# Kernel tuning notes

Measured on AMD Instinct MI355X. Metric: run time of the kernel, lower is better.

Reference implementation:

```python
import jax
import jax.numpy as jnp
from jax import lax

D_MODEL = 2048
BATCH = 2
SEQ = 16384
DEPTH = 2

N_A_LAYERS = DEPTH // 2
N_B_LAYERS = DEPTH - N_A_LAYERS
RMS_EPS = 1e-6

RET_HEADS = 8
RET_QK_DIM = D_MODEL // RET_HEADS
RET_V_DIM = 2 * RET_QK_DIM
RET_CHUNK = 128
ROPE_BASE = 10000.0
RET_PROJ = 2 * RET_HEADS * RET_QK_DIM + 2 * RET_HEADS * RET_V_DIM

NSA_Q_HEADS = 16
NSA_KV_HEADS = 4
NSA_GROUP = NSA_Q_HEADS // NSA_KV_HEADS
NSA_HEAD_DIM = 128
N_BRANCH = 3
CMP_BLOCK = 32
CMP_STRIDE = 16
CMP_HIDDEN = 256
SLC_BLOCK = 64
SLC_TOPK = 16
WIN = 512
NSA_Q_BLOCK = 64
CMP_RATIO = CMP_BLOCK // CMP_STRIDE
SLC_RATIO = SLC_BLOCK // CMP_STRIDE
NSA_Q_PROJ = NSA_Q_HEADS * NSA_HEAD_DIM + N_BRANCH * NSA_Q_HEADS
NSA_KV_PROJ = 2 * N_BRANCH * NSA_KV_HEADS * NSA_HEAD_DIM
NEG = -1e30
SEL_FORCE = 1e30

D_FF = 4096
CONV_W = 3


def rmsnorm(x, gain):
    xf = x.astype(jnp.float32)
    y = xf * lax.rsqrt(jnp.mean(xf * xf, axis=-1, keepdims=True) + RMS_EPS)
    return (y * gain.astype(jnp.float32)).astype(x.dtype)


def rotary(x, pos):
    half = x.shape[-1] // 2
    freqs = ROPE_BASE ** (-jnp.arange(half, dtype=jnp.float32) / half)
    ang = pos[:, None] * freqs[None, :]
    cos = jnp.cos(ang)[None, :, None, :]
    sin = jnp.sin(ang)[None, :, None, :]
    x1 = x[..., :half].astype(jnp.float32)
    x2 = x[..., half:].astype(jnp.float32)
    return jnp.concatenate([x1 * cos - x2 * sin, x1 * sin + x2 * cos], axis=-1).astype(x.dtype)


def retention(xn, w_in, gn_gain, w_out):
    B, S, _ = xn.shape
    H, dk, dv, C = RET_HEADS, RET_QK_DIM, RET_V_DIM, RET_CHUNK
    nC = S // C
    proj = xn @ w_in
    q, k, v, g = jnp.split(proj, [H * dk, 2 * H * dk, 2 * H * dk + H * dv], axis=-1)
    pos = jnp.arange(S, dtype=jnp.float32)
    q = rotary(q.reshape(B, S, H, dk), pos)
    k = rotary(k.reshape(B, S, H, dk), pos) * (dk ** -0.5)
    v = v.reshape(B, S, H, dv)

    def chunks(t):
        return t.reshape(B, nC, C, H, t.shape[-1]).transpose(0, 3, 1, 2, 4)

    qc, kc, vc = chunks(q), chunks(k), chunks(v)
    log_gamma = jnp.log(1.0 - 2.0 ** (-5.0 - jnp.arange(H, dtype=jnp.float32)))
    idx = jnp.arange(C, dtype=jnp.float32)
    diff = idx[:, None] - idx[None, :]
    decay_in = jnp.where(diff >= 0, jnp.exp(jnp.maximum(diff, 0.0)[None] * log_gamma[:, None, None]), 0.0)
    scores = jnp.einsum('bhnqd,bhnkd->bhnqk', qc, kc) * decay_in[None, :, None]
    inner = jnp.einsum('bhnqk,bhnke->bhnqe', scores, vc)

    q_decay = jnp.exp((idx[None, :] + 1.0) * log_gamma[:, None])
    k_decay = jnp.exp((C - 1.0 - idx[None, :]) * log_gamma[:, None])
    chunk_decay = jnp.exp(C * log_gamma)

    def step(state, inp):
        q_i, k_i, v_i = inp
        cross = jnp.einsum('bhqd,bhde->bhqe', q_i, state) * q_decay[None, :, :, None]
        state = state * chunk_decay[None, :, None, None] + jnp.einsum(
            'bhkd,bhke->bhde', k_i * k_decay[None, :, :, None], v_i)
        return state, cross

    state0 = jnp.zeros((B, H, dk, dv), jnp.float32)
    xs = (qc.transpose(2, 0, 1, 3, 4), kc.transpose(2, 0, 1, 3, 4), vc.transpose(2, 0, 1, 3, 4))
    _, cross = lax.scan(step, state0, xs)
    out = inner + cross.transpose(1, 2, 0, 3, 4)
    out = out.transpose(0, 2, 3, 1, 4).reshape(B, S, H, dv).astype(jnp.float32)
    mu = jnp.mean(out, axis=-1, keepdims=True)
    var = jnp.mean(jnp.square(out - mu), axis=-1, keepdims=True)
    out = ((out - mu) * lax.rsqrt(var + RMS_EPS)).reshape(B, S, H * dv) * gn_gain.astype(jnp.float32)
    y = jax.nn.silu(g.astype(jnp.float32)) * out
    return y.astype(xn.dtype) @ w_out


def conv_ffn(xn, w_in, conv_w, conv_b, w_out):
    S = xn.shape[1]
    u = xn @ w_in
    up = jnp.pad(u, ((0, 0), (CONV_W - 1, 0), (0, 0)))
    c = conv_b
    for tap in range(CONV_W):
        c = c + up[:, tap:tap + S] * conv_w[tap]
    a, b = jnp.split(c, 2, axis=-1)
    return (jax.nn.silu(a) * b) @ w_out


def compress_blocks(t, pe, w1, w2):
    B, S, H, d = t.shape
    n = S // CMP_STRIDE
    n_cmp = n - CMP_RATIO + 1
    ch = t.reshape(B, n, CMP_STRIDE, H, d)
    blocks = jnp.concatenate([ch[:, r:r + n_cmp] for r in range(CMP_RATIO)], axis=2)
    blocks = blocks + pe[None, None, :, None, :]
    blocks = blocks.transpose(0, 1, 3, 2, 4).reshape(B, n_cmp, H, CMP_BLOCK * d)
    return jax.nn.gelu(blocks @ w1) @ w2


def nsa_shared_kv(hn, w_kv, cmp_pe_k, cmp_w1_k, cmp_w2_k, cmp_pe_v, cmp_w1_v, cmp_w2_v):
    B, S, _ = hn.shape
    kv = (hn @ w_kv).reshape(B, S, 2 * N_BRANCH, NSA_KV_HEADS, NSA_HEAD_DIM)
    k_cmp = compress_blocks(kv[:, :, 0], cmp_pe_k, cmp_w1_k, cmp_w2_k)
    v_cmp = compress_blocks(kv[:, :, 1], cmp_pe_v, cmp_w1_v, cmp_w2_v)
    return (k_cmp, v_cmp, kv[:, :, 2], kv[:, :, 3], kv[:, :, 4], kv[:, :, 5])


def nsa_attention(xn, w_q, w_o, k_cmp, v_cmp, k_slc, v_slc, k_win, v_win):
    B, S, _ = xn.shape
    Hkv, G, d, Qb = NSA_KV_HEADS, NSA_GROUP, NSA_HEAD_DIM, NSA_Q_BLOCK
    proj = xn @ w_q
    q = proj[..., :NSA_Q_HEADS * d].reshape(B, S, Hkv, G, d) * (d ** -0.5)
    gates = jax.nn.sigmoid(proj[..., NSA_Q_HEADS * d:].astype(jnp.float32)).reshape(B, S, Hkv, G, N_BRANCH)
    n_cmp = k_cmp.shape[1]
    n_sel = S // SLC_BLOCK
    top_k = min(SLC_TOPK, n_sel)
    cmp_end = jnp.arange(n_cmp) * CMP_STRIDE + CMP_BLOCK - 1
    ks_blk = k_slc.reshape(B, n_sel, SLC_BLOCK, Hkv, d).transpose(0, 3, 1, 2, 4)
    vs_blk = v_slc.reshape(B, n_sel, SLC_BLOCK, Hkv, d).transpose(0, 3, 1, 2, 4)
    kw_pad = jnp.pad(k_win, ((0, 0), (WIN, 0), (0, 0), (0, 0)))
    vw_pad = jnp.pad(v_win, ((0, 0), (WIN, 0), (0, 0), (0, 0)))
    bi = jnp.arange(B)[:, None, None, None]
    hi = jnp.arange(Hkv)[None, None, :, None]
    j_sel = jnp.arange(n_sel)

    def block(start):
        qb = lax.dynamic_slice_in_dim(q, start, Qb, axis=1)
        gb = lax.dynamic_slice_in_dim(gates, start, Qb, axis=1)
        t = start + jnp.arange(Qb)
        s = jnp.einsum('bqhgd,bchd->bhgqc', qb, k_cmp).astype(jnp.float32)
        m_cmp = cmp_end[None, :] <= t[:, None]
        p_cmp = jax.nn.softmax(jnp.where(m_cmp, s, NEG), axis=-1) * m_cmp
        o_cmp = jnp.einsum('bhgqc,bchd->bqhgd', p_cmp.astype(v_cmp.dtype), v_cmp)
        imp = p_cmp.sum(axis=2)
        imp = jnp.pad(imp, ((0, 0), (0, 0), (0, 0), (CMP_RATIO - 1, CMP_RATIO - 1)))
        p_slc = imp[..., 0:SLC_RATIO * n_sel:SLC_RATIO]
        for r in range(1, SLC_RATIO + CMP_RATIO - 1):
            p_slc = p_slc + imp[..., r:r + SLC_RATIO * n_sel:SLC_RATIO]
        cur = t // SLC_BLOCK
        forced = (j_sel[None, :] == 0) | (j_sel[None, :] == cur[:, None]) | (j_sel[None, :] == cur[:, None] - 1)
        valid = j_sel[None, :] <= cur[:, None]
        sel_score = jnp.where(forced, SEL_FORCE, jnp.where(valid, p_slc, NEG))
        _, idx = lax.top_k(sel_score.transpose(0, 2, 1, 3), top_k)
        kg = ks_blk[bi, hi, idx].reshape(B, Qb, Hkv, top_k * SLC_BLOCK, d)
        vg = vs_blk[bi, hi, idx].reshape(B, Qb, Hkv, top_k * SLC_BLOCK, d)
        tok = (idx[..., None] * SLC_BLOCK + jnp.arange(SLC_BLOCK)).reshape(B, Qb, Hkv, top_k * SLC_BLOCK)
        m_slc = (tok <= t[None, :, None, None])[:, :, :, None, :]
        s = jnp.einsum('bqhgd,bqhkd->bqhgk', qb, kg).astype(jnp.float32)
        p = jax.nn.softmax(jnp.where(m_slc, s, NEG), axis=-1)
        o_slc = jnp.einsum('bqhgk,bqhkd->bqhgd', p.astype(vg.dtype), vg)
        kw = lax.dynamic_slice_in_dim(kw_pad, start, WIN + Qb, axis=1)
        vw = lax.dynamic_slice_in_dim(vw_pad, start, WIN + Qb, axis=1)
        pos = start - WIN + jnp.arange(WIN + Qb)
        m_win = (pos[None, :] <= t[:, None]) & (pos[None, :] > t[:, None] - WIN) & (pos[None, :] >= 0)
        s = jnp.einsum('bqhgd,bkhd->bhgqk', qb, kw).astype(jnp.float32)
        p = jax.nn.softmax(jnp.where(m_win, s, NEG), axis=-1)
        o_win = jnp.einsum('bhgqk,bkhd->bqhgd', p.astype(vw.dtype), vw)
        o = gb[..., 0:1] * o_cmp + gb[..., 1:2] * o_slc + gb[..., 2:3] * o_win
        return o.astype(xn.dtype)

    starts = jnp.arange(S // Qb) * Qb
    out = lax.map(block, starts)
    out = out.transpose(1, 0, 2, 3, 4, 5).reshape(B, S, NSA_Q_HEADS * d)
    return out @ w_o


def setup_inputs(seed: int = 0) -> dict:
    key = jax.random.key(seed)
    ks = jax.random.split(key, 24)
    f32 = jnp.float32
    d = NSA_HEAD_DIM

    def nrm(k, shape, scale):
        return jax.random.normal(k, shape, f32) * scale

    return {
        "x": nrm(ks[0], (BATCH, SEQ, D_MODEL), 1.0),
        "norm_mix_gain": 1.0 + nrm(ks[1], (DEPTH, D_MODEL), 0.02),
        "norm_ffn_gain": 1.0 + nrm(ks[2], (DEPTH, D_MODEL), 0.02),
# ... rest of the reference not shown
```

## Files before the change

kernel.hip:

```cpp
#include <hip/hip_runtime.h>
#include <hip/hip_cooperative_groups.h>
#include <cstdio>
namespace cg = cooperative_groups;

#ifndef MULTI
#define MULTI 0
#endif

#define LAS __attribute__((address_space(3)))
typedef unsigned short bf16_t;
typedef short bf16x8 __attribute__((ext_vector_type(8)));
typedef float f32x4 __attribute__((ext_vector_type(4)));
typedef unsigned u32x2 __attribute__((ext_vector_type(2)));
typedef unsigned u32x4 __attribute__((ext_vector_type(4)));

constexpr int S_ = 16384, D_ = 2048;
constexpr size_t MiB = 1048576;
constexpr size_t OFF_W_RIN = 0, OFF_W_ROUT = 48 * MiB, OFF_W_KV = 64 * MiB, OFF_W_C1K = 76 * MiB, OFF_W_C1V = 78 * MiB,
                 OFF_W_C2K = 80 * MiB, OFF_W_C2V = 80 * MiB + 131072, OFF_W_Q = 81 * MiB, OFF_W_O = 90 * MiB,
                 OFF_W_FIN = 98 * MiB  , OFF_W_FOUT = 162 * MiB  , OFF_ROPE = 194 * MiB, OFF_PEB = 210 * MiB, OFF_BAR = 210 * MiB + 65536,
                 OFF_XN = 211 * MiB, OFF_ACT = 275 * MiB;
constexpr size_t OFF_Q = OFF_ACT, OFF_K = OFF_ACT + 64 * MiB, OFF_KTD = OFF_ACT + 128 * MiB, OFF_VT = OFF_ACT + 192 * MiB,
                 OFF_ST = OFF_ACT + 320 * MiB, OFF_SD = OFF_ACT + 448 * MiB, OFF_Y = OFF_ACT + 512 * MiB, WS_NEED = OFF_ACT + 640 * MiB;
constexpr size_t OFF_U = OFF_ACT, OFF_AB = OFF_ACT + 256 * MiB;
constexpr size_t OFF_HN = OFF_ACT, OFF_KVTOK = OFF_ACT + 64 * MiB, OFF_KVT = OFF_ACT + 129 * MiB, OFF_QB = OFF_ACT + 161 * MiB,
                 OFF_GATES = OFF_ACT + 225 * MiB, OFF_H1 = OFF_ACT + 229 * MiB, OFF_KCMP = OFF_ACT + 233 * MiB, OFF_VCMPT = OFF_ACT + 234 * MiB,
                 OFF_ATT = OFF_ACT + 235 * MiB, OFF_OACC = OFF_ACT + 299 * MiB;

struct Params {
    const float* x; const float* norm_mix; const float* norm_ffn; const float* ret_w_in; const float* ret_gn; const float* ret_w_out;
    const float* kv_gain; const float* w_kv; const float* pe_k; const float* w1_k; const float* w2_k; const float* pe_v; const float* w1_v;
    const float* w2_v; const float* w_q; const float* w_o; const float* ffn_w_in; const float* ffn_conv_w; const float* ffn_conv_b;
    const float* ffn_w_out; const float* final_gain; float* out; unsigned char* ws;
};

typedef const __attribute__((address_space(4))) Params* CP;
__device__ __forceinline__ int ltid() { int t = threadIdx.x; asm volatile("" : "+v"(t)); return t; }
__device__ __forceinline__ unsigned pk_bf16(float lo, float hi) { unsigned r; asm("v_cvt_pk_bf16_f32 %0, %1, %2" : "=v"(r) : "v"(lo), "v"(hi)); return r; }
__device__ __forceinline__ float bflo(unsigned v) { return __uint_as_float(v << 16); }
__device__ __forceinline__ float bfhi(unsigned v) { return __uint_as_float(v & 0xffff0000u); }
__device__ __forceinline__ float fexp2(float x) { return __builtin_amdgcn_exp2f(x); }
__device__ __forceinline__ float frcp(float x) { return __builtin_amdgcn_rcpf(x); }
__device__ __forceinline__ float log2gamma(int h) { return log2f(1.0f - exp2f(-5.0f - (float)h)); }
__device__ __forceinline__ float sigmoidf_(float x) { return frcp(1.0f + fexp2(-1.4426950408889634f * x)); }

constexpr int HTB = 128 * 64 * 2;
__device__ __forceinline__ int lds_byte(int r, int c) { const int st = (r >> 4) * 2 + (c >> 5), rr = r & 15, cc = c & 31, ob = rr * 64 + cc * 2; return st * 1024 + (ob ^ (((ob >> 9) & 1) << 5)); }
__device__ __forceinline__ void stage_rc(int b, int& R, int& C) { const int st = b / 1024, sb = b % 1024, swz = sb ^ (((sb >> 9) & 1) << 5); R = (st >> 1) * 16 + swz / 64; C = (st & 1) * 32 + (swz % 64) / 2; }
__device__ __forceinline__ void tile_order(int L, int nM, int nN, int& pm, int& pn) {
    const int nwg = nM * nN; int wgid = L;
    { const int q = nwg / 8, r = nwg % 8, xcd = wgid % 8, off = wgid / 8; wgid = (xcd < r ? xcd * (q + 1) : r * (q + 1) + (xcd - r) * q) + off; }
    const int nig = 8 * nN, gid = wgid / nig, fm = gid * 8, gsz = (nM - fm) < 8 ? (nM - fm) : 8;
    pm = fm + ((wgid % nig) % gsz); pn = (wgid % nig) / gsz;
}
struct UInfo { const char* a; const char* b; int r0, c0, x0, x1; };
typedef f32x4 AccT[2][2][4][2];

template <class P>
__device__ __forceinline__ void gemm_phase(LAS unsigned char* lds, const P& pb, int cofs = 0) {
    const int tid = ltid(), wid = __builtin_amdgcn_readfirstlane(tid >> 6), lane = tid & 63, wr = wid >> 2, wc = wid & 3, fr = lane & 15, fq = lane >> 4;
    const int nt = pb.nt, G = gridDim.x, c = (int)blockIdx.x - cofs; const long nun = pb.nunits();
    if (c < 0 || c >= nun) return;
    unsigned voffA[2], voffB[2];
#pragma unroll
    for (int i = 0; i < 2; ++i) { int R, C; stage_rc(tid * 16 + i * 8192, R, C); voffA[i] = pb.rowA(R) + (unsigned)C * 2u; const int rho = R & 31; const int Rb = P::PERM ? ((R & ~31) + 8 * ((rho & 15) >> 2) + 4 * (rho >> 4) + (rho & 3)) : R; voffB[i] = (unsigned)Rb * pb.ldb + (unsigned)C * 2u; }
    const size_t hsA = pb.rowA(128), hsB = (size_t)128 * pb.ldb;
    const unsigned ldsw = (unsigned)wid * 1024u;
    const int aoff = lds_byte(wr * 64 + fr, fq * 8), boff = lds_byte(wc * 32 + fr, fq * 8);
// ... 72 lines not shown

#define EPI_ROWS for (int ai = 0; ai < 2; ++ai) for (int m = 0; m < 4; ++m)
#define EPI_COLS for (int bj = 0; bj < 2; ++bj) for (int n = 0; n < 2; ++n)
#define EPI_ROW (128 * ai + 64 * wr + 16 * m + fr)
#define EPI_COL (128 * bj + 32 * wc + 16 * n + 4 * fq)

template <class Epi> struct Prob2D {
    static constexpr bool PERM = Epi::PERM;
    const char* A; const char* B; unsigned lda, ldb; int nt, nM, nN; Epi e;
    __device__ __forceinline__ long nunits() const { return (long)nM * nN; }
    __device__ __forceinline__ unsigned rowA(int R) const { return (unsigned)R * lda; }
    __device__ __forceinline__ void unit(long L, UInfo& u) const { int pm, pn; tile_order((int)L, nM, nN, pm, pn); u.a = A + (size_t)pm * 256 * lda; u.b = B + (size_t)pn * 256 * ldb; u.r0 = pm * 256; u.c0 = pn * 256; u.x0 = 0; u.x1 = 0; }
    __device__ __forceinline__ size_t aK(int kt) const { return (size_t)kt * 128; }
    __device__ __forceinline__ size_t bK(int kt) const { return (size_t)kt * 128; }
    __device__ __forceinline__ void epi(const AccT& acc, const UInfo& u, int wr, int wc, int fr, int fq) const { e(acc, u, wr, wc, fr, fq); }
};
struct EpiStore { static constexpr bool PERM = true; bf16_t* O; size_t ldc;
    __device__ __forceinline__ void operator()(const AccT& acc, const UInfo& u, int wr, int wc, int fr, int fq) const {
#pragma unroll
        EPI_ROWS { bf16_t* rp = O + (size_t)(u.r0 + EPI_ROW) * ldc + u.c0;
#pragma unroll
            for (int bj = 0; bj < 2; ++bj) { const f32x4 v = acc[ai][bj][m][0], v2 = acc[ai][bj][m][1]; *(u32x4*)(rp + 128 * bj + 32 * wc + 8 * fq) = (u32x4){pk_bf16(v[0], v[1]), pk_bf16(v[2], v[3]), pk_bf16(v2[0], v2[1]), pk_bf16(v2[2], v2[3])}; } }
    } };
struct EpiRes { static constexpr bool PERM = false; const float* R; float* O;
    __device__ __forceinline__ void operator()(const AccT& acc, const UInfo& u, int wr, int wc, int fr, int fq) const {
#pragma unroll
        EPI_ROWS { const size_t ro = (size_t)(u.r0 + EPI_ROW) * 2048 + u.c0;
#pragma unroll
            EPI_COLS { const f32x4 r = *(const f32x4*)(R + ro + EPI_COL); *(f32x4*)(O + ro + EPI_COL) = r + acc[ai][bj][m][n]; } }
    } };
struct EpiGate { static constexpr bool PERM = true; bf16_t* Y;
    __device__ __forceinline__ void operator()(const AccT& acc, const UInfo& u, int wr, int wc, int fr, int fq) const {
#pragma unroll
        EPI_ROWS { bf16_t* rp = Y + (size_t)(u.r0 + EPI_ROW) * 4096 + u.c0;
#pragma unroll
            for (int bj = 0; bj < 2; ++bj) { const f32x4 g = acc[ai][bj][m][0], h = acc[ai][bj][m][1]; bf16_t* cp = rp + 128 * bj + 32 * wc + 8 * fq; const u32x4 y = *(const u32x4*)cp;
                const float o0 = g[0] * sigmoidf_(g[0]) * bflo(y[0]), o1 = g[1] * sigmoidf_(g[1]) * bfhi(y[0]), o2 = g[2] * sigmoidf_(g[2]) * bflo(y[1]), o3 = g[3] * sigmoidf_(g[3]) * bfhi(y[1]);
                const float o4 = h[0] * sigmoidf_(h[0]) * bflo(y[2]), o5 = h[1] * sigmoidf_(h[1]) * bfhi(y[2]), o6 = h[2] * sigmoidf_(h[2]) * bflo(y[3]), o7 = h[3] * sigmoidf_(h[3]) * bfhi(y[3]);
                *(u32x4*)cp = (u32x4){pk_bf16(o0, o1), pk_bf16(o2, o3), pk_bf16(o4, o5), pk_bf16(o6, o7)}; } }
    } };
struct EpiQK { static constexpr bool PERM = false; bf16_t* Q; bf16_t* K; bf16_t* KTD; const float2* rope;
    __device__ __forceinline__ void operator()(const AccT& acc, const UInfo& u, int wr, int wc, int fr, int fq) const {
        const int hidx = u.c0 >> 8; const bool isk = hidx >= 8; const int hh = hidx & 7; const float l2g = log2gamma(hh);
        bf16_t* dst = (isk ? K : Q) + hh * 256; const float sc = isk ? 0.0625f : 1.0f;
#pragma unroll
        EPI_ROWS { const int t = u.r0 + EPI_ROW; const float kd = fexp2((float)(255 - (t & 255)) * l2g);
#pragma unroll
            for (int n = 0; n < 2; ++n) { const int dd = 32 * wc + 16 * n + 4 * fq;
                const f32x4 x1 = acc[ai][0][m][n], x2 = acc[ai][1][m][n]; const f32x4 cs0 = *(const f32x4*)(rope + (size_t)t * 128 + dd), cs1 = *(const f32x4*)(rope + (size_t)t * 128 + dd + 2);
                float y1[4], y2[4];
                y1[0] = (x1[0] * cs0[0] - x2[0] * cs0[1]) * sc; y2[0] = (x1[0] * cs0[1] + x2[0] * cs0[0]) * sc;
                y1[1] = (x1[1] * cs0[2] - x2[1] * cs0[3]) * sc; y2[1] = (x1[1] * cs0[3] + x2[1] * cs0[2]) * sc;
                y1[2] = (x1[2] * cs1[0] - x2[2] * cs1[1]) * sc; y2[2] = (x1[2] * cs1[1] + x2[2] * cs1[0]) * sc;
                y1[3] = (x1[3] * cs1[2] - x2[3] * cs1[3]) * sc; y2[3] = (x1[3] * cs1[3] + x2[3] * cs1[2]) * sc;
                *(u32x2*)(dst + (size_t)t * 2048 + dd) = (u32x2){pk_bf16(y1[0], y1[1]), pk_bf16(y1[2], y1[3])};
                *(u32x2*)(dst + (size_t)t * 2048 + 128 + dd) = (u32x2){pk_bf16(y2[0], y2[1]), pk_bf16(y2[2], y2[3])};
                if (isk) {
#pragma unroll
                    for (int j = 0; j < 4; ++j) { KTD[(size_t)(hh * 256 + dd + j) * S_ + t] = (bf16_t)(pk_bf16(y1[j] * kd, 0.f) & 0xffffu); KTD[(size_t)(hh * 256 + 128 + dd + j) * S_ + t] = (bf16_t)(pk_bf16(y2[j] * kd, 0.f) & 0xffffu); }
                } } }
    } };
struct EpiQproj { static constexpr bool PERM = false; bf16_t* QB; float* gates;
    __device__ __forceinline__ void operator()(const AccT& acc, const UInfo& u, int wr, int wc, int fr, int fq) const {
#pragma unroll
        EPI_ROWS { const int t = u.r0 + EPI_ROW;
#pragma unroll
            EPI_COLS { const int col = u.c0 + EPI_COL; const f32x4 v = acc[ai][bj][m][n];
                if (col < 2048) *(u32x2*)(QB + (size_t)t * 2048 + col) = (u32x2){pk_bf16(v[0] * 0.08838834764831845f, v[1] * 0.08838834764831845f), pk_bf16(v[2] * 0.08838834764831845f, v[3] * 0.08838834764831845f)};
                else if (col < 2096) *(f32x4*)(gates + (size_t)t * 48 + (col - 2048)) = (f32x4){sigmoidf_(v[0]), sigmoidf_(v[1]), sigmoidf_(v[2]), sigmoidf_(v[3])}; } }
    } };
__device__ __forceinline__ float gelu_tanh(float x) { const float y = 0.7978845608028654f * (x + 0.044715f * x * x * x); const float e = fexp2(2.0f * 1.4426950408889634f * y); const float th = 1.0f - 2.0f * frcp(e + 1.0f); return 0.5f * x * (1.0f + th); }
struct EpiGelu { static constexpr bool PERM = false; bf16_t* H; const float* bias;
    __device__ __forceinline__ void operator()(const AccT& acc, const UInfo& u, int wr, int wc, int fr, int fq) const {
#pragma unroll
        EPI_ROWS { bf16_t* rp = H + (size_t)(u.r0 + EPI_ROW) * 256;
#pragma unroll
            EPI_COLS { const int col = EPI_COL; const f32x4 v = acc[ai][bj][m][n]; const f32x4 bb = *(const f32x4*)(bias + col);
                *(u32x2*)(rp + col) = (u32x2){pk_bf16(gelu_tanh(v[0] + bb[0]), gelu_tanh(v[1] + bb[1])), pk_bf16(gelu_tanh(v[2] + bb[2]), gelu_tanh(v[3] + bb[3]))}; } }
    } };
struct EpiKcmp { static constexpr bool PERM = false; bf16_t* KC;
    __device__ __forceinline__ void operator()(const AccT& acc, const UInfo& u, int wr, int wc, int fr, int fq) const {
#pragma unroll
        EPI_ROWS { const int r = u.r0 + EPI_ROW, i = r >> 2, h = r & 3;
#pragma unroll
            for (int n = 0; n < 2; ++n) { const int col = 32 * wc + 16 * n + 4 * fq; f32x4 v = acc[ai][0][m][n]; if (i == 1023) v = (f32x4){0.f, 0.f, 0.f, 0.f};
                *(u32x2*)(KC + ((size_t)h * 1024 + i) * 128 + col) = (u32x2){pk_bf16(v[0], v[1]), pk_bf16(v[2], v[3])}; } }
    } };
struct EpiVcmp { static constexpr bool PERM = false; bf16_t* VC;
    __device__ __forceinline__ void operator()(const AccT& acc, const UInfo& u, int wr, int wc, int fr, int fq) const {
#pragma unroll
// ... 45 lines not shown
                for (int j = 0; j < 4; ++j) { o[j] = (s + j <= i) ? v[j] * fexp2(-(float)(s + j + 1) * l2g) : 0.f; o[4 + j] = (s + 4 + j <= i) ? v2[j] * fexp2(-(float)(s + 4 + j + 1) * l2g) : 0.f; }
                *(u32x4*)(rp + s) = (u32x4){pk_bf16(o[0], o[1]), pk_bf16(o[2], o[3]), pk_bf16(o[4], o[5]), pk_bf16(o[6], o[7])}; } }
    }
};
struct ProbOut {
    static constexpr bool PERM = true;
    const char* Q; const char* ST; long dA, dB; bf16_t* Y; int nt;
    __device__ __forceinline__ long nunits() const { return 8 * 64 * 2; }
    __device__ __forceinline__ unsigned rowA(int R) const { return (unsigned)R * 4096u; }
    static constexpr unsigned ldb = 32768u;
    __device__ __forceinline__ void unit(long L, UInfo& u) const { const int pn = (int)L & 1, c = ((int)L >> 1) & 63, h = (int)L >> 7;
        u.a = Q + ((size_t)(c * 256) * 2048 + h * 256) * 2; u.b = ST + ((size_t)(h * 512 + pn * 256) * S_ + c * 256) * 2; u.r0 = c * 256; u.c0 = h * 512 + pn * 256; u.x0 = h; u.x1 = 0; }
    __device__ __forceinline__ size_t aK(int kt) const { return kt < 4 ? (size_t)kt * 128 : (size_t)(dA + (long)(kt - 4) * 128); }
    __device__ __forceinline__ size_t bK(int kt) const { return kt < 4 ? (size_t)kt * 128 : (size_t)(dB + (long)(kt - 4) * 128); }
    __device__ __forceinline__ void epi(const AccT& acc, const UInfo& u, int wr, int wc, int fr, int fq) const {
        const float l2g = log2gamma(u.x0);
#pragma unroll
        EPI_ROWS { const int i = EPI_ROW; const float qd = fexp2((float)(i + 1) * l2g); bf16_t* rp = Y + (size_t)(u.r0 + i) * 4096 + u.c0;
#pragma unroll
            for (int bj = 0; bj < 2; ++bj) { const f32x4 v = acc[ai][bj][m][0] * qd, v2 = acc[ai][bj][m][1] * qd; *(u32x4*)(rp + 128 * bj + 32 * wc + 8 * fq) = (u32x4){pk_bf16(v[0], v[1]), pk_bf16(v[2], v[3]), pk_bf16(v2[0], v2[1]), pk_bf16(v2[2], v2[3])}; } }
    }
};

__device__ __forceinline__ float shx(float v, int m, int lane) { return __int_as_float(__builtin_amdgcn_ds_bpermute((lane ^ m) << 2, __float_as_int(v))); }
__device__ __forceinline__ unsigned long long shx64(unsigned long long v, int m, int lane) {
    const unsigned lo = (unsigned)__builtin_amdgcn_ds_bpermute((lane ^ m) << 2, (int)(unsigned)v), hi = (unsigned)__builtin_amdgcn_ds_bpermute((lane ^ m) << 2, (int)(unsigned)(v >> 32));
    return ((unsigned long long)hi << 32) | lo; }
__device__ __forceinline__ float wave_sum(float v, int lane) {
#pragma unroll
    for (int o = 32; o >= 1; o >>= 1) v += shx(v, o, lane);
    return v;
}
__device__ __forceinline__ void transpose_job(const float* __restrict__ src, bf16_t* __restrict__ dst, int K, int N, int Npad, int kvperm, LAS float* tile) {
    const int tk = K / 64, tn = Npad / 64, ntile = tk * tn; const int tid = ltid();
    for (int t = blockIdx.x; t < ntile; t += gridDim.x) {
        const int k0 = (t % tk) * 64, n0 = (t / tk) * 64;
        { const int r0 = tid >> 6, cc = tid & 63;
#pragma unroll
          for (int i = 0; i < 8; ++i) { const int r = r0 + 8 * i, n = n0 + cc; tile[r * 65 + cc] = (n < N) ? src[(size_t)(k0 + r) * N + n] : 0.f; } }
        __syncthreads();
        { const int rr = tid >> 3, cc = (tid & 7) * 8; float v[8];
#pragma unroll
          for (int j = 0; j < 8; ++j) v[j] = tile[(cc + j) * 65 + rr];
          int n = n0 + rr; if (kvperm) { const int j = n >> 9; const int jp = (j == 3) ? 4 : ((j == 4) ? 3 : j); n = jp * 512 + (n & 511); }
          *(u32x4*)(dst + (size_t)n * K + k0 + cc) = (u32x4){pk_bf16(v[0], v[1]), pk_bf16(v[2], v[3]), pk_bf16(v[4], v[5]), pk_bf16(v[6], v[7])}; }
        __syncthreads();
    }
}
__device__ __forceinline__ void prep_phase(CP p, LAS unsigned char* lds) {
    LAS float* tile = (LAS float*)lds; unsigned char* ws = p->ws;
    transpose_job(p->ret_w_in, (bf16_t*)(ws + OFF_W_RIN), 2048, 12288, 12288, 0, tile);
    transpose_job(p->ret_w_out, (bf16_t*)(ws + OFF_W_ROUT), 4096, 2048, 2048, 0, tile);
    transpose_job(p->w_kv, (bf16_t*)(ws + OFF_W_KV), 2048, 3072, 3072, 1, tile);
    transpose_job(p->w1_k, (bf16_t*)(ws + OFF_W_C1K), 4096, 256, 256, 0, tile);
    transpose_job(p->w1_v, (bf16_t*)(ws + OFF_W_C1V), 4096, 256, 256, 0, tile);
    transpose_job(p->w2_k, (bf16_t*)(ws + OFF_W_C2K), 256, 128, 256, 0, tile);
    transpose_job(p->w2_v, (bf16_t*)(ws + OFF_W_C2V), 256, 128, 256, 0, tile);
    transpose_job(p->w_q, (bf16_t*)(ws + OFF_W_Q), 2048, 2096, 2304, 0, tile);
    transpose_job(p->w_o, (bf16_t*)(ws + OFF_W_O), 2048, 2048, 2048, 0, tile);
    transpose_job(p->ffn_w_in, (bf16_t*)(ws + OFF_W_FIN), 2048, 8192, 8192, 0, tile);
    transpose_job(p->ffn_w_in + (size_t)2048 * 8192, (bf16_t*)(ws + OFF_W_FIN + 32 * MiB), 2048, 8192, 8192, 0, tile);
    transpose_job(p->ffn_w_out, (bf16_t*)(ws + OFF_W_FOUT), 4096, 2048, 2048, 0, tile);
    transpose_job(p->ffn_w_out + (size_t)4096 * 2048, (bf16_t*)(ws + OFF_W_FOUT + 16 * MiB), 4096, 2048, 2048, 0, tile);
    { float2* rope = (float2*)(ws + OFF_ROPE); const int gsz = gridDim.x * 512;
      for (int i = blockIdx.x * 512 + ltid(); i < S_ * 128; i += gsz) { const int t = i >> 7, dd = i & 127;
          const float freq = exp2f(-(float)dd * (13.287712379549449f / 128.0f)); const double rev = (double)t * (double)freq * 0.15915494309189535;
          const float fx = (float)(rev - rint(rev)); rope[i] = make_float2(__builtin_amdgcn_cosf(fx), __builtin_amdgcn_sinf(fx)); } }
    if (blockIdx.x < 128) { const int kv = blockIdx.x >> 6, oc = blockIdx.x & 63; const float* pe = kv ? p->pe_v : p->pe_k; const float* w1 = kv ? p->w1_v : p->w1_k; float* peb = (float*)(ws + OFF_PEB) + kv * 256;
        const int tid = ltid(), g = tid >> 7, r = tid & 127, n = 4 * oc + g; float s = 0.f;
#pragma unroll 8
        for (int j = 0; j < 32; ++j) { const int k = r + 128 * j; s += pe[k] * w1[(size_t)k * 256 + n]; }
        s = wave_sum(s, tid & 63);
        __syncthreads(); if ((tid & 63) == 0) tile[tid >> 6] = s; __syncthreads();
        if (tid < 4) peb[4 * oc + tid] = tile[2 * tid] + tile[2 * tid + 1];
        __syncthreads(); }
}
__device__ __forceinline__ void rmsnorm_phase(const float* h, const float* g1, bf16_t* o1, const float* g2, bf16_t* o2) {
    const int w = ltid() >> 6, lane = ltid() & 63;
    for (int row = blockIdx.x * 8 + w; row < S_; row += gridDim.x * 8) {
        const f32x4* p = (const f32x4*)(h + (size_t)row * 2048); f32x4 v[8]; float ss = 0.f;
#pragma unroll
        for (int i = 0; i < 8; ++i) { v[i] = p[lane + 64 * i]; ss += v[i][0] * v[i][0] + v[i][1] * v[i][1] + v[i][2] * v[i][2] + v[i][3] * v[i][3]; }
        ss = wave_sum(ss, lane); const float r = rsqrtf(ss * (1.0f / 2048.0f) + 1e-6f);
#pragma unroll
        for (int i = 0; i < 8; ++i) { const int col = (lane + 64 * i) * 4; const f32x4 g = *(const f32x4*)(g1 + col);
            *(u32x2*)(o1 + (size_t)row * 2048 + col) = (u32x2){pk_bf16(v[i][0] * r * g[0], v[i][1] * r * g[1]), pk_bf16(v[i][2] * r * g[2], v[i][3] * r * g[3])};
// ... 347 lines not shown
    case 2: {
        Prob2D<EpiQK> g1{(const char*)XN, (const char*)(ws + OFF_W_RIN), 4096u, 4096u, 32, 64, 16, EpiQK{(bf16_t*)(ws + OFF_Q), (bf16_t*)(ws + OFF_K), (bf16_t*)(ws + OFF_KTD), (const float2*)(ws + OFF_ROPE)}};
        gemm_phase(lds, g1);
        Prob2D<EpiStore> g2{(const char*)(ws + OFF_W_RIN) + (size_t)4096 * 4096, (const char*)XN, 4096u, 4096u, 32, 16, 64, EpiStore{(bf16_t*)(ws + OFF_VT), (size_t)S_}};
        gemm_phase(lds, g2);
    } break;
    case 3: {
        ProbKV g3{(const char*)(ws + OFF_VT), (const char*)(ws + OFF_KTD), (bf16_t*)(ws + OFF_ST), 4};
        gemm_phase(lds, g3);
        ProbS g4{(const char*)(ws + OFF_Q), (const char*)(ws + OFF_K), (bf16_t*)(ws + OFF_SD), 4};
        gemm_phase(lds, g4);
    } break;
    case 4: scan_phase((bf16_t*)(ws + OFF_ST)); break;
    case 5: {
        ProbOut g5{(const char*)(ws + OFF_Q), (const char*)(ws + OFF_ST), (long)OFF_SD - (long)OFF_Q, (long)OFF_VT - (long)OFF_ST, (bf16_t*)(ws + OFF_Y), 8};
        gemm_phase(lds, g5);
    } break;
    case 6: gn_phase((bf16_t*)(ws + OFF_Y), p->ret_gn); break;
    case 7: {
        Prob2D<EpiGate> g6{(const char*)XN, (const char*)(ws + OFF_W_RIN) + (size_t)8192 * 4096, 4096u, 4096u, 32, 64, 16, EpiGate{(bf16_t*)(ws + OFF_Y)}};
        gemm_phase(lds, g6);
    } break;
    case 8: {
        Prob2D<EpiRes> g7{(const char*)(ws + OFF_Y), (const char*)(ws + OFF_W_ROUT), 8192u, 8192u, 64, 64, 8, EpiRes{xb, hb}};
        gemm_phase(lds, g7);
    } break;
    case 9: case 19: rmsnorm_phase(hb, p->norm_ffn + layer * 2048, XN, nullptr, nullptr); break;
    case 10: case 20: {
        Prob2D<EpiStore> g8{(const char*)XN, (const char*)(ws + OFF_W_FIN + (size_t)layer * 32 * MiB), 4096u, 4096u, 32, 64, 32, EpiStore{(bf16_t*)(ws + OFF_U), (size_t)8192}};
        gemm_phase(lds, g8);
    } break;
    case 11: case 21: conv_phase((const bf16_t*)(ws + OFF_U), (bf16_t*)(ws + OFF_AB), p->ffn_conv_w + (size_t)layer * 3 * 8192, p->ffn_conv_b + (size_t)layer * 8192); break;
    case 12: case 22: {
        Prob2D<EpiRes> g9{(const char*)(ws + OFF_AB), (const char*)(ws + OFF_W_FOUT + (size_t)layer * 16 * MiB), 8192u, 8192u, 64, 64, 8, EpiRes{hb, hb}};
        gemm_phase(lds, g9);
    } break;
    case 13: rmsnorm_phase(hb, p->norm_mix + 2048, XN, p->kv_gain, (bf16_t*)(ws + OFF_HN)); break;
    case 14: {
        Prob2D<EpiStore> g10{(const char*)(ws + OFF_HN), (const char*)(ws + OFF_W_KV), 4096u, 4096u, 32, 64, 8, EpiStore{(bf16_t*)(ws + OFF_KVTOK), (size_t)2048}};
        gemm_phase(lds, g10);
        Prob2D<EpiStore> g11{(const char*)(ws + OFF_W_KV) + (size_t)2048 * 4096, (const char*)(ws + OFF_HN), 4096u, 4096u, 32, 4, 64, EpiStore{(bf16_t*)(ws + OFF_KVT), (size_t)S_}};
        gemm_phase(lds, g11);
    } break;
    case 15: {
        ProbCmp1 a{(const char*)(ws + OFF_KVTOK), (const char*)(ws + OFF_W_C1K), 8192u, 64, 16, EpiGelu{(bf16_t*)(ws + OFF_H1), (const float*)(ws + OFF_PEB)}};
        gemm_phase(lds, a, (int)gridDim.x - 32);
        ProbCmp1 v{(const char*)(ws + OFF_KVTOK) + 1024, (const char*)(ws + OFF_W_C1V), 8192u, 64, 16, EpiGelu{(bf16_t*)(ws + OFF_H1) + 4096 * 256, (const float*)(ws + OFF_PEB) + 256}};
        gemm_phase(lds, v, (int)gridDim.x - 16);
        Prob2D<EpiQproj> g12{(const char*)XN, (const char*)(ws + OFF_W_Q), 4096u, 4096u, 32, 64, 9, EpiQproj{(bf16_t*)(ws + OFF_QB), (float*)(ws + OFF_GATES)}};
        gemm_phase(lds, g12);
    } break;
    case 16: {
        Prob2D<EpiKcmp> a{(const char*)(ws + OFF_H1), (const char*)(ws + OFF_W_C2K), 512u, 512u, 4, 16, 1, EpiKcmp{(bf16_t*)(ws + OFF_KCMP)}};
        gemm_phase(lds, a);
        Prob2D<EpiVcmp> v{(const char*)(ws + OFF_W_C2V), (const char*)(ws + OFF_H1) + (size_t)4096 * 256 * 2, 512u, 512u, 4, 1, 16, EpiVcmp{(bf16_t*)(ws + OFF_VCMPT)}};
        gemm_phase(lds, v);
    } break;
    case 17: attn_phase(ws, lds); break;
    case 18: {
        Prob2D<EpiRes> g{(const char*)(ws + OFF_ATT), (const char*)(ws + OFF_W_O), 4096u, 4096u, 32, 64, 8, EpiRes{hb, hb}};
        gemm_phase(lds, g);
    } break;
    case 23: finalnorm_phase(hb, p->final_gain); break;
    default: break;
    }
}

#if MULTI
__global__ void __launch_bounds__(512) phase_kernel(Params p, int ph, int b) {
    extern __shared__ __attribute__((aligned(16))) unsigned char shm[];
    run_phase((CP)__builtin_amdgcn_kernarg_segment_ptr(), ph, b, (LAS unsigned char*)shm);
}
#else
__global__ void __launch_bounds__(512) mega_kernel(Params p) {
    extern __shared__ __attribute__((aligned(16))) unsigned char shm[];
    cg::grid_group grid = cg::this_grid();
    CP cp = (CP)__builtin_amdgcn_kernarg_segment_ptr();
    volatile LAS unsigned* st = (volatile LAS unsigned*)((LAS unsigned char*)shm + LDS_ST);
    if (threadIdx.x == 0) { st[0] = 0u; st[1] = 0u; st[2] = 0u; st[3] = 0u; }
    __syncthreads();
    XcdBarrier xb = xcd_barrier_post((unsigned*)(cp->ws + OFF_BAR), st);
    run_phase(cp, 0, 0, (LAS unsigned char*)shm);
    grid.sync();
    for (int b = 0; b < 2; ++b)
        for (int ph = 1; ph <= NPH; ++ph) {
#ifdef PROBE_PH
            const int reps = (ph == PROBE_PH || ph == PROBE_PH2) ? 2 : 1;
#else
            const int reps = 1;
#endif
            for (int rep = 0; rep < reps; ++rep) { run_phase(cp, ph, b, (LAS unsigned char*)shm); xcd_barrier(xb); } }
}
#endif

constexpr int LDS_BYTES = LDS_ST + 16;
extern "C" void kernel_launch(void* const* d_in, const int* in_sizes, int n_in, void* d_out, int out_size, void* d_ws, size_t ws_size, hipStream_t stream) {
    static int grid = 0;
    if (grid == 0) {
        if (n_in != 21 || out_size != 2 * S_ * D_ || ws_size < WS_NEED) { fprintf(stderr, "kernel_launch: unexpected shapes/ws (n_in %d out %d ws %zu need %zu)\n", n_in, out_size, ws_size, (size_t)WS_NEED); grid = -1; return; }
#if MULTI
        if (hipFuncSetAttribute((const void*)phase_kernel, hipFuncAttributeMaxDynamicSharedMemorySize, LDS_BYTES) != hipSuccess) { fprintf(stderr, "hipFuncSetAttribute failed\n"); grid = -1; return; }
#else
        if (hipFuncSetAttribute((const void*)mega_kernel, hipFuncAttributeMaxDynamicSharedMemorySize, LDS_BYTES) != hipSuccess) { fprintf(stderr, "hipFuncSetAttribute failed\n"); grid = -1; return; }
#endif
        int dev = 0, cus = 0; hipGetDevice(&dev); hipDeviceGetAttribute(&cus, hipDeviceAttributeMultiprocessorCount, dev);
        grid = cus > 0 ? cus : 256;
    }
    if (grid < 0) return;
// ... 16 lines not shown
```

Before: 11.62 ms.

## Fuse RMSNorm into residual GEMM epilogues and fold gains into weights

Removes the standalone RMSNorm phases (9, 13, 19) and their grid barriers. The residual-add epilogue now writes an un-normalized bf16 copy of h and atomically accumulates per-row sums of squares. The following GEMMs apply the rsqrt scale in their epilogues, per row or per column for the transposed KV GEMM. Norm gains are folded into the transposed weights at setup. This adds atomics and a sum-of-squares zeroing pass, and computes the norm on unscaled bf16 inputs, which changes numerics slightly.

```diff
diff --git a/kernel.hip b/kernel.hip
--- a/kernel.hip
+++ b/kernel.hip
@@ -18,7 +18,7 @@
 constexpr size_t MiB = 1048576;
 constexpr size_t OFF_W_RIN = 0, OFF_W_ROUT = 48 * MiB, OFF_W_KV = 64 * MiB, OFF_W_C1K = 76 * MiB, OFF_W_C1V = 78 * MiB,
                  OFF_W_C2K = 80 * MiB, OFF_W_C2V = 80 * MiB + 131072, OFF_W_Q = 81 * MiB, OFF_W_O = 90 * MiB,
-                 OFF_W_FIN = 98 * MiB  , OFF_W_FOUT = 162 * MiB  , OFF_ROPE = 194 * MiB, OFF_PEB = 210 * MiB, OFF_BAR = 210 * MiB + 65536,
+                 OFF_W_FIN = 98 * MiB  , OFF_W_FOUT = 162 * MiB  , OFF_ROPE = 194 * MiB, OFF_PEB = 210 * MiB, OFF_BAR = 210 * MiB + 65536, OFF_SS = 210 * MiB + 131072  ,
                  OFF_XN = 211 * MiB, OFF_ACT = 275 * MiB;
 constexpr size_t OFF_Q = OFF_ACT, OFF_K = OFF_ACT + 64 * MiB, OFF_KTD = OFF_ACT + 128 * MiB, OFF_VT = OFF_ACT + 192 * MiB,
                  OFF_ST = OFF_ACT + 320 * MiB, OFF_SD = OFF_ACT + 448 * MiB, OFF_Y = OFF_ACT + 512 * MiB, WS_NEED = OFF_ACT + 640 * MiB;
@@ -44,6 +44,15 @@
 __device__ __forceinline__ float log2gamma(int h) { return log2f(1.0f - exp2f(-5.0f - (float)h)); }
 __device__ __forceinline__ float sigmoidf_(float x) { return frcp(1.0f + fexp2(-1.4426950408889634f * x)); }
 
+__device__ __forceinline__ float shx(float v, int m, int lane) { return __int_as_float(__builtin_amdgcn_ds_bpermute((lane ^ m) << 2, __float_as_int(v))); }
+__device__ __forceinline__ unsigned long long shx64(unsigned long long v, int m, int lane) {
+    const unsigned lo = (unsigned)__builtin_amdgcn_ds_bpermute((lane ^ m) << 2, (int)(unsigned)v), hi = (unsigned)__builtin_amdgcn_ds_bpermute((lane ^ m) << 2, (int)(unsigned)(v >> 32));
+    return ((unsigned long long)hi << 32) | lo; }
+__device__ __forceinline__ float wave_sum(float v, int lane) {
+#pragma unroll
+    for (int o = 32; o >= 1; o >>= 1) v += shx(v, o, lane);
+    return v;
+}
 constexpr int HTB = 128 * 64 * 2;
 __device__ __forceinline__ int lds_byte(int r, int c) { const int st = (r >> 4) * 2 + (c >> 5), rr = r & 15, cc = c & 31, ob = rr * 64 + cc * 2; return st * 1024 + (ob ^ (((ob >> 9) & 1) << 5)); }
 __device__ __forceinline__ void stage_rc(int b, int& R, int& C) { const int st = b / 1024, sb = b % 1024, swz = sb ^ (((sb >> 9) & 1) << 5); R = (st >> 1) * 16 + swz / 64; C = (st & 1) * 32 + (swz % 64) / 2; }
@@ -162,12 +171,35 @@
 #pragma unroll
             for (int bj = 0; bj < 2; ++bj) { const f32x4 v = acc[ai][bj][m][0], v2 = acc[ai][bj][m][1]; *(u32x4*)(rp + 128 * bj + 32 * wc + 8 * fq) = (u32x4){pk_bf16(v[0], v[1]), pk_bf16(v[2], v[3]), pk_bf16(v2[0], v2[1]), pk_bf16(v2[2], v2[3])}; } }
     } };
-struct EpiRes { static constexpr bool PERM = false; const float* R; float* O;
-    __device__ __forceinline__ void operator()(const AccT& acc, const UInfo& u, int wr, int wc, int fr, int fq) const {
-#pragma unroll
-        EPI_ROWS { const size_t ro = (size_t)(u.r0 + EPI_ROW) * 2048 + u.c0;
-#pragma unroll
-            EPI_COLS { const f32x4 r = *(const f32x4*)(R + ro + EPI_COL); *(f32x4*)(O + ro + EPI_COL) = r + acc[ai][bj][m][n]; } }
+struct EpiRes { static constexpr bool PERM = false; const float* R; float* O; bf16_t* HB; float* ss;
+    __device__ __forceinline__ void operator()(const AccT& acc, const UInfo& u, int wr, int wc, int fr, int fq) const {
+#pragma unroll
+        EPI_ROWS { const size_t ro = (size_t)(u.r0 + EPI_ROW) * 2048 + u.c0; float sq = 0.f;
+#pragma unroll
+            EPI_COLS { const f32x4 r = *(const f32x4*)(R + ro + EPI_COL); const f32x4 o = r + acc[ai][bj][m][n]; *(f32x4*)(O + ro + EPI_COL) = o;
+                if (HB) { *(u32x2*)(HB + ro + EPI_COL) = (u32x2){pk_bf16(o[0], o[1]), pk_bf16(o[2], o[3])}; sq += o[0] * o[0] + o[1] * o[1] + o[2] * o[2] + o[3] * o[3]; } }
+            if (HB) { const int lane = fq * 16 + fr; sq += shx(sq, 16, lane); sq += shx(sq, 32, lane); if (fq == 0) atomicAdd(ss + u.r0 + EPI_ROW, sq); } }
+    } };
+struct EpiStoreRS { static constexpr bool PERM = true; bf16_t* O; size_t ldc; const float* ss;
+    __device__ __forceinline__ void operator()(const AccT& acc, const UInfo& u, int wr, int wc, int fr, int fq) const {
+#pragma unroll
+        EPI_ROWS { const int row = u.r0 + EPI_ROW; const float rs = rsqrtf(ss[row] * (1.0f / 2048.0f) + 1e-6f); bf16_t* rp = O + (size_t)row * ldc + u.c0;
+#pragma unroll
+            for (int bj = 0; bj < 2; ++bj) { const f32x4 v = acc[ai][bj][m][0] * rs, v2 = acc[ai][bj][m][1] * rs; *(u32x4*)(rp + 128 * bj + 32 * wc + 8 * fq) = (u32x4){pk_bf16(v[0], v[1]), pk_bf16(v[2], v[3]), pk_bf16(v2[0], v2[1]), pk_bf16(v2[2], v2[3])}; } }
+    } };
+struct EpiStoreCS { static constexpr bool PERM = true; bf16_t* O; size_t ldc; const float* ss;
+    __device__ __forceinline__ void operator()(const AccT& acc, const UInfo& u, int wr, int wc, int fr, int fq) const {
+        f32x4 rs[2][2];
+#pragma unroll
+        for (int bj = 0; bj < 2; ++bj)
+#pragma unroll
+            for (int n = 0; n < 2; ++n) { const f32x4 s4 = *(const f32x4*)(ss + u.c0 + 128 * bj + 32 * wc + 8 * fq + 4 * n);
+#pragma unroll
+                for (int j = 0; j < 4; ++j) rs[bj][n][j] = rsqrtf(s4[j] * (1.0f / 2048.0f) + 1e-6f); }
+#pragma unroll
+        EPI_ROWS { bf16_t* rp = O + (size_t)(u.r0 + EPI_ROW) * ldc + u.c0;
+#pragma unroll
+            for (int bj = 0; bj < 2; ++bj) { const f32x4 v = acc[ai][bj][m][0] * rs[bj][0], v2 = acc[ai][bj][m][1] * rs[bj][1]; *(u32x4*)(rp + 128 * bj + 32 * wc + 8 * fq) = (u32x4){pk_bf16(v[0], v[1]), pk_bf16(v[2], v[3]), pk_bf16(v2[0], v2[1]), pk_bf16(v2[2], v2[3])}; } }
     } };
 struct EpiGate { static constexpr bool PERM = true; bf16_t* Y;
     __device__ __forceinline__ void operator()(const AccT& acc, const UInfo& u, int wr, int wc, int fr, int fq) const {
@@ -200,12 +232,12 @@
                     for (int j = 0; j < 4; ++j) { KTD[(size_t)(hh * 256 + dd + j) * S_ + t] = (bf16_t)(pk_bf16(y1[j] * kd, 0.f) & 0xffffu); KTD[(size_t)(hh * 256 + 128 + dd + j) * S_ + t] = (bf16_t)(pk_bf16(y2[j] * kd, 0.f) & 0xffffu); }
                 } } }
     } };
-struct EpiQproj { static constexpr bool PERM = false; bf16_t* QB; float* gates;
-    __device__ __forceinline__ void operator()(const AccT& acc, const UInfo& u, int wr, int wc, int fr, int fq) const {
-#pragma unroll
-        EPI_ROWS { const int t = u.r0 + EPI_ROW;
-#pragma unroll
-            EPI_COLS { const int col = u.c0 + EPI_COL; const f32x4 v = acc[ai][bj][m][n];
+struct EpiQproj { static constexpr bool PERM = false; bf16_t* QB; float* gates; const float* ss;
+    __device__ __forceinline__ void operator()(const AccT& acc, const UInfo& u, int wr, int wc, int fr, int fq) const {
+#pragma unroll
+        EPI_ROWS { const int t = u.r0 + EPI_ROW; const float rs = rsqrtf(ss[t] * (1.0f / 2048.0f) + 1e-6f);
+#pragma unroll
+            EPI_COLS { const int col = u.c0 + EPI_COL; const f32x4 v = acc[ai][bj][m][n] * rs;
                 if (col < 2048) *(u32x2*)(QB + (size_t)t * 2048 + col) = (u32x2){pk_bf16(v[0] * 0.08838834764831845f, v[1] * 0.08838834764831845f), pk_bf16(v[2] * 0.08838834764831845f, v[3] * 0.08838834764831845f)};
                 else if (col < 2096) *(f32x4*)(gates + (size_t)t * 48 + (col - 2048)) = (f32x4){sigmoidf_(v[0]), sigmoidf_(v[1]), sigmoidf_(v[2]), sigmoidf_(v[3])}; } }
     } };
@@ -297,22 +329,13 @@
     }
 };
 
-__device__ __forceinline__ float shx(float v, int m, int lane) { return __int_as_float(__builtin_amdgcn_ds_bpermute((lane ^ m) << 2, __float_as_int(v))); }
-__device__ __forceinline__ unsigned long long shx64(unsigned long long v, int m, int lane) {
-    const unsigned lo = (unsigned)__builtin_amdgcn_ds_bpermute((lane ^ m) << 2, (int)(unsigned)v), hi = (unsigned)__builtin_amdgcn_ds_bpermute((lane ^ m) << 2, (int)(unsigned)(v >> 32));
-    return ((unsigned long long)hi << 32) | lo; }
-__device__ __forceinline__ float wave_sum(float v, int lane) {
-#pragma unroll
-    for (int o = 32; o >= 1; o >>= 1) v += shx(v, o, lane);
-    return v;
-}
-__device__ __forceinline__ void transpose_job(const float* __restrict__ src, bf16_t* __restrict__ dst, int K, int N, int Npad, int kvperm, LAS float* tile) {
+__device__ __forceinline__ void transpose_job(const float* __restrict__ src, bf16_t* __restrict__ dst, int K, int N, int Npad, int kvperm, LAS float* tile, const float* gain = nullptr) {
     const int tk = K / 64, tn = Npad / 64, ntile = tk * tn; const int tid = ltid();
     for (int t = blockIdx.x; t < ntile; t += gridDim.x) {
         const int k0 = (t % tk) * 64, n0 = (t / tk) * 64;
         { const int r0 = tid >> 6, cc = tid & 63;
 #pragma unroll
-          for (int i = 0; i < 8; ++i) { const int r = r0 + 8 * i, n = n0 + cc; tile[r * 65 + cc] = (n < N) ? src[(size_t)(k0 + r) * N + n] : 0.f; } }
+          for (int i = 0; i < 8; ++i) { const int r = r0 + 8 * i, n = n0 + cc; const float gk = gain ? gain[k0 + r] : 1.0f; tile[r * 65 + cc] = (n < N) ? src[(size_t)(k0 + r) * N + n] * gk : 0.f; } }
         __syncthreads();
         { const int rr = tid >> 3, cc = (tid & 7) * 8; float v[8];
 #pragma unroll
@@ -326,17 +349,18 @@
     LAS float* tile = (LAS float*)lds; unsigned char* ws = p->ws;
     transpose_job(p->ret_w_in, (bf16_t*)(ws + OFF_W_RIN), 2048, 12288, 12288, 0, tile);
     transpose_job(p->ret_w_out, (bf16_t*)(ws + OFF_W_ROUT), 4096, 2048, 2048, 0, tile);
-    transpose_job(p->w_kv, (bf16_t*)(ws + OFF_W_KV), 2048, 3072, 3072, 1, tile);
+    transpose_job(p->w_kv, (bf16_t*)(ws + OFF_W_KV), 2048, 3072, 3072, 1, tile, p->kv_gain);
     transpose_job(p->w1_k, (bf16_t*)(ws + OFF_W_C1K), 4096, 256, 256, 0, tile);
     transpose_job(p->w1_v, (bf16_t*)(ws + OFF_W_C1V), 4096, 256, 256, 0, tile);
     transpose_job(p->w2_k, (bf16_t*)(ws + OFF_W_C2K), 256, 128, 256, 0, tile);
     transpose_job(p->w2_v, (bf16_t*)(ws + OFF_W_C2V), 256, 128, 256, 0, tile);
-    transpose_job(p->w_q, (bf16_t*)(ws + OFF_W_Q), 2048, 2096, 2304, 0, tile);
+    transpose_job(p->w_q, (bf16_t*)(ws + OFF_W_Q), 2048, 2096, 2304, 0, tile, p->norm_mix + 2048);
     transpose_job(p->w_o, (bf16_t*)(ws + OFF_W_O), 2048, 2048, 2048, 0, tile);
-    transpose_job(p->ffn_w_in, (bf16_t*)(ws + OFF_W_FIN), 2048, 8192, 8192, 0, tile);
-    transpose_job(p->ffn_w_in + (size_t)2048 * 8192, (bf16_t*)(ws + OFF_W_FIN + 32 * MiB), 2048, 8192, 8192, 0, tile);
+    transpose_job(p->ffn_w_in, (bf16_t*)(ws + OFF_W_FIN), 2048, 8192, 8192, 0, tile, p->norm_ffn);
+    transpose_job(p->ffn_w_in + (size_t)2048 * 8192, (bf16_t*)(ws + OFF_W_FIN + 32 * MiB), 2048, 8192, 8192, 0, tile, p->norm_ffn + 2048);
     transpose_job(p->ffn_w_out, (bf16_t*)(ws + OFF_W_FOUT), 4096, 2048, 2048, 0, tile);
     transpose_job(p->ffn_w_out + (size_t)4096 * 2048, (bf16_t*)(ws + OFF_W_FOUT + 16 * MiB), 4096, 2048, 2048, 0, tile);
+    { float* ss = (float*)(ws + OFF_SS); for (int i = blockIdx.x * 512 + ltid(); i < 8 * S_; i += gridDim.x * 512) ss[i] = 0.f; }
     { float2* rope = (float2*)(ws + OFF_ROPE); const int gsz = gridDim.x * 512;
       for (int i = blockIdx.x * 512 + ltid(); i < S_ * 128; i += gsz) { const int t = i >> 7, dd = i & 127;
           const float freq = exp2f(-(float)dd * (13.287712379549449f / 128.0f)); const double rev = (double)t * (double)freq * 0.15915494309189535;
@@ -730,24 +754,23 @@
         gemm_phase(lds, g6);
     } break;
     case 8: {
-        Prob2D<EpiRes> g7{(const char*)(ws + OFF_Y), (const char*)(ws + OFF_W_ROUT), 8192u, 8192u, 64, 64, 8, EpiRes{xb, hb}};
+        Prob2D<EpiRes> g7{(const char*)(ws + OFF_Y), (const char*)(ws + OFF_W_ROUT), 8192u, 8192u, 64, 64, 8, EpiRes{xb, hb, XN, (float*)(ws + OFF_SS) + (size_t)(b * 4 + 0) * S_}};
         gemm_phase(lds, g7);
     } break;
-    case 9: case 19: rmsnorm_phase(hb, p->norm_ffn + layer * 2048, XN, nullptr, nullptr); break;
     case 10: case 20: {
-        Prob2D<EpiStore> g8{(const char*)XN, (const char*)(ws + OFF_W_FIN + (size_t)layer * 32 * MiB), 4096u, 4096u, 32, 64, 32, EpiStore{(bf16_t*)(ws + OFF_U), (size_t)8192}};
+        Prob2D<EpiStoreRS> g8{(const char*)XN, (const char*)(ws + OFF_W_FIN + (size_t)layer * 32 * MiB), 4096u, 4096u, 32, 64, 32, EpiStoreRS{(bf16_t*)(ws + OFF_U), (size_t)8192, (const float*)(ws + OFF_SS) + (size_t)(b * 4 + (layer ? 2 : 0)) * S_}};
         gemm_phase(lds, g8);
     } break;
     case 11: case 21: conv_phase((const bf16_t*)(ws + OFF_U), (bf16_t*)(ws + OFF_AB), p->ffn_conv_w + (size_t)layer * 3 * 8192, p->ffn_conv_b + (size_t)layer * 8192); break;
     case 12: case 22: {
-        Prob2D<EpiRes> g9{(const char*)(ws + OFF_AB), (const char*)(ws + OFF_W_FOUT + (size_t)layer * 16 * MiB), 8192u, 8192u, 64, 64, 8, EpiRes{hb, hb}};
+        Prob2D<EpiRes> g9{(const char*)(ws + OFF_AB), (const char*)(ws + OFF_W_FOUT + (size_t)layer * 16 * MiB), 8192u, 8192u, 64, 64, 8, EpiRes{hb, hb, layer ? (bf16_t*)nullptr : XN, layer ? (float*)nullptr : (float*)(ws + OFF_SS) + (size_t)(b * 4 + 1) * S_}};
         gemm_phase(lds, g9);
     } break;
-    case 13: rmsnorm_phase(hb, p->norm_mix + 2048, XN, p->kv_gain, (bf16_t*)(ws + OFF_HN)); break;
     case 14: {
-        Prob2D<EpiStore> g10{(const char*)(ws + OFF_HN), (const char*)(ws + OFF_W_KV), 4096u, 4096u, 32, 64, 8, EpiStore{(bf16_t*)(ws + OFF_KVTOK), (size_t)2048}};
+        const float* ss1 = (const float*)(ws + OFF_SS) + (size_t)(b * 4 + 1) * S_;
+        Prob2D<EpiStoreRS> g10{(const char*)XN, (const char*)(ws + OFF_W_KV), 4096u, 4096u, 32, 64, 8, EpiStoreRS{(bf16_t*)(ws + OFF_KVTOK), (size_t)2048, ss1}};
         gemm_phase(lds, g10);
-        Prob2D<EpiStore> g11{(const char*)(ws + OFF_W_KV) + (size_t)2048 * 4096, (const char*)(ws + OFF_HN), 4096u, 4096u, 32, 4, 64, EpiStore{(bf16_t*)(ws + OFF_KVT), (size_t)S_}};
+        Prob2D<EpiStoreCS> g11{(const char*)(ws + OFF_W_KV) + (size_t)2048 * 4096, (const char*)XN, 4096u, 4096u, 32, 4, 64, EpiStoreCS{(bf16_t*)(ws + OFF_KVT), (size_t)S_, ss1}};
         gemm_phase(lds, g11);
     } break;
     case 15: {
@@ -755,7 +778,7 @@
         gemm_phase(lds, a, (int)gridDim.x - 32);
         ProbCmp1 v{(const char*)(ws + OFF_KVTOK) + 1024, (const char*)(ws + OFF_W_C1V), 8192u, 64, 16, EpiGelu{(bf16_t*)(ws + OFF_H1) + 4096 * 256, (const float*)(ws + OFF_PEB) + 256}};
         gemm_phase(lds, v, (int)gridDim.x - 16);
-        Prob2D<EpiQproj> g12{(const char*)XN, (const char*)(ws + OFF_W_Q), 4096u, 4096u, 32, 64, 9, EpiQproj{(bf16_t*)(ws + OFF_QB), (float*)(ws + OFF_GATES)}};
+        Prob2D<EpiQproj> g12{(const char*)XN, (const char*)(ws + OFF_W_Q), 4096u, 4096u, 32, 64, 9, EpiQproj{(bf16_t*)(ws + OFF_QB), (float*)(ws + OFF_GATES), (const float*)(ws + OFF_SS) + (size_t)(b * 4 + 1) * S_}};
         gemm_phase(lds, g12);
     } break;
     case 16: {
@@ -766,7 +789,7 @@
     } break;
     case 17: attn_phase(ws, lds); break;
     case 18: {
-        Prob2D<EpiRes> g{(const char*)(ws + OFF_ATT), (const char*)(ws + OFF_W_O), 4096u, 4096u, 32, 64, 8, EpiRes{hb, hb}};
+        Prob2D<EpiRes> g{(const char*)(ws + OFF_ATT), (const char*)(ws + OFF_W_O), 4096u, 4096u, 32, 64, 8, EpiRes{hb, hb, XN, (float*)(ws + OFF_SS) + (size_t)(b * 4 + 2) * S_}};
         gemm_phase(lds, g);
     } break;
     case 23: finalnorm_phase(hb, p->final_gain); break;
@@ -792,6 +815,7 @@
     grid.sync();
     for (int b = 0; b < 2; ++b)
         for (int ph = 1; ph <= NPH; ++ph) {
+            if (ph == 9 || ph == 13 || ph == 19) continue;
 #ifdef PROBE_PH
             const int reps = (ph == PROBE_PH || ph == PROBE_PH2) ? 2 : 1;
 #else
```

After: 11.54 ms. No clear change (-0.7%).
